# Kernel optimization log

Hardware: AMD Instinct MI355X
Metric: run time of the kernel (lower is better)

The kernel has to match this reference:

```python
"""One inference step of a hybrid decoder layer stack (Hymba-style parallel head groups).

Each layer: x + W_o [ GLA_heads(RMSNorm(x)) ; ConformerConv_groups(RMSNorm(x)) ]  (one combined input
projection whose columns are partitioned between the two mixers, one output projection), then
x + SwiGLU(RMSNorm(x)).  A final RMSNorm ends the trunk.

Inputs:
  x_prompt   (BATCH, SEQ, D_MODEL)         new sequences, positions 0..SEQ-1
  x_sample   (DEC_BATCH, DEC_SEQ, D_MODEL) new tokens at positions PAST_LEN..PAST_LEN+DEC_SEQ-1
  state_gla  (DEPTH, DEC_BATCH, N_HEADS_A, HEAD_K, HEAD_V)  GLA recurrent matrix state
  state_conv (DEPTH, DEC_BATCH, CONV_W-1, D_CONV)           last CONV_W-1 GLU outputs (depthwise conv input)
  weights (leading DEPTH axis except norm_final)
Outputs (tuple):
  y_prompt          (BATCH, SEQ, D_MODEL)
  y_sample          (DEC_BATCH, DEC_SEQ, D_MODEL)
  new_gla_prompt    (DEPTH, BATCH, N_HEADS_A, HEAD_K, HEAD_V)
  new_conv_prompt   (DEPTH, BATCH, CONV_W-1, D_CONV)
  new_gla_sample    (DEPTH, DEC_BATCH, N_HEADS_A, HEAD_K, HEAD_V)
  new_conv_sample   (DEPTH, DEC_BATCH, CONV_W-1, D_CONV)
"""
import jax, jax.numpy as jnp
from jax import lax
import numpy as np

D_MODEL = 2048
BATCH = 4
SEQ = 2048
DEPTH = 1
DEC_BATCH = 128
DEC_SEQ = 1

D_MIX = D_MODEL
D_A = D_MIX // 2
D_CONV = D_MIX - D_A
N_HEADS_A = 4
HEAD_V = D_A // N_HEADS_A
D_K = D_A // 2
HEAD_K = D_K // N_HEADS_A
GATE_RANK = 16
GATE_NORM = 16.0
CHUNK = 16
CONV_W = 31
D_FF = ((8 * D_MODEL // 3 + 255) // 256) * 256
IN_SIZES = (D_K, D_K, D_A, GATE_RANK, D_A, 2 * D_CONV)
IN_COLS = sum(IN_SIZES)
IN_SPLITS = tuple(int(s) for s in np.cumsum(IN_SIZES)[:-1])
RMS_EPS = 1e-6
LN_EPS = 1e-5


def rmsnorm(x, g):
    xf = x.astype(jnp.float32)
    y = xf * lax.rsqrt(jnp.mean(xf * xf, axis=-1, keepdims=True) + RMS_EPS)
    return (y * g.astype(jnp.float32)).astype(x.dtype)


def layernorm(x, g, b):
    xf = x.astype(jnp.float32)
    mu = jnp.mean(xf, axis=-1, keepdims=True)
    xc = xf - mu
    y = xc * lax.rsqrt(jnp.mean(xc * xc, axis=-1, keepdims=True) + LN_EPS)
    return (y * g.astype(jnp.float32) + b.astype(jnp.float32)).astype(x.dtype)


def gla_recurrence(q, k, v, log_a, s0):
    """Per-token gated linear attention S_t = diag(a_t) S_{t-1} + k_t^T v_t, o_t = q_t S_t,
    evaluated in chunks of CHUNK tokens (exact per-token causality inside each chunk).
    q,k,log_a: (B,T,H,DK); v: (B,T,H,DV); s0: (B,H,DK,DV). Returns o (B,T,H,DV) f32, S (B,H,DK,DV) f32."""
    B, T, H, DK = q.shape
    DV = v.shape[-1]
    n = -(-T // CHUNK)
    pad = n * CHUNK - T
    padf = lambda a: jnp.pad(a.astype(jnp.float32), ((0, 0), (0, pad), (0, 0), (0, 0)))
    to_chunks = lambda a: padf(a).reshape(B, n, CHUNK, H, a.shape[-1]).transpose(1, 0, 3, 2, 4)
    qc, kc, vc, gc = to_chunks(q), to_chunks(k), to_chunks(v), to_chunks(log_a)
    causal = jnp.tril(jnp.ones((CHUNK, CHUNK), dtype=bool))[:, :, None]

    def step(S, inp):
        qi, ki, vi, gi = inp
        b = jnp.cumsum(gi, axis=-2)
        diff = b[..., :, None, :] - b[..., None, :, :]
        decay = jnp.exp(jnp.where(causal, diff, -jnp.inf))
        A = jnp.einsum('bhid,bhjd,bhijd->bhij', qi, ki, decay)
        o = jnp.einsum('bhij,bhjv->bhiv', A, vi) + jnp.einsum('bhid,bhdv->bhiv', qi * jnp.exp(b), S)
        b_last = b[..., -1:, :]
        S = jnp.exp(b_last[..., 0, :])[..., None] * S + jnp.einsum(
            'bhjd,bhjv->bhdv', ki * jnp.exp(b_last - b), vi)
        return S, o

    S, o = lax.scan(step, s0.astype(jnp.float32), (qc, kc, vc, gc))
    o = o.transpose(1, 0, 3, 2, 4).reshape(B, n * CHUNK, H, DV)[:, :T]
    return o, S


def causal_depthwise_conv(u, buf, w, b):
    """u: (B,T,C) new rows; buf: (B,CONV_W-1,C) previous rows; w: (CONV_W,C); b: (C,)."""
    full = jnp.concatenate([buf.astype(u.dtype), u], axis=1)
    y = lax.conv_general_dilated(
        full, w.astype(u.dtype)[:, None, :], window_strides=(1,), padding='VALID',
        dimension_numbers=('NWC', 'WIO', 'NWC'), feature_group_count=u.shape[-1])
    return y + b.astype(u.dtype), full[:, -(CONV_W - 1):]


def hybrid_layer(x, s_gla, s_conv, norm_mix, w_in, w_gate_up, b_gate, gla_norm,
                 conv_w, conv_b, conv_ln_g, conv_ln_b, w_out, norm_ffn, w_ffn_in, w_ffn_out):
    B, T, _ = x.shape
    h = rmsnorm(x, norm_mix)
    z = h @ w_in
    q, k, v, g_lr, g_out, u = jnp.split(z, IN_SPLITS, axis=-1)
    q = q.reshape(B, T, N_HEADS_A, HEAD_K) * (HEAD_K ** -0.5)
    k = k.reshape(B, T, N_HEADS_A, HEAD_K)
    v = v.reshape(B, T, N_HEADS_A, HEAD_V)
    gate_logit = (g_lr @ w_gate_up + b_gate).astype(jnp.float32)
    log_a = (jax.nn.log_sigmoid(gate_logit) / GATE_NORM).reshape(B, T, N_HEADS_A, HEAD_K)
    o, S_new = gla_recurrence(q, k, v, log_a, s_gla)
    o = rmsnorm(o, gla_norm) * jax.nn.silu(g_out.reshape(B, T, N_HEADS_A, HEAD_V).astype(jnp.float32))
    o_a = o.reshape(B, T, D_A).astype(x.dtype)
    ua, ug = jnp.split(u, 2, axis=-1)
    glu = ua * jax.nn.sigmoid(ug)
    c, conv_buf_new = causal_depthwise_conv(glu, s_conv, conv_w, conv_b)
    c = jax.nn.silu(layernorm(c, conv_ln_g, conv_ln_b))
    x = x + jnp.concatenate([o_a, c], axis=-1) @ w_out
    hf = rmsnorm(x, norm_ffn) @ w_ffn_in
    f_gate, f_up = jnp.split(hf, 2, axis=-1)
    x = x + (jax.nn.silu(f_gate) * f_up) @ w_ffn_out
    return x, S_new.astype(x.dtype), conv_buf_new.astype(x.dtype)


def setup_inputs(seed: int = 0) -> dict:
    key = jax.random.key(seed)
    ks = jax.random.split(key, 20)
    nrm = lambda k, shape, s: jax.random.normal(k, shape, jnp.float32) * s
    return {
        "x_prompt": nrm(ks[0], (BATCH, SEQ, D_MODEL), 1.0),
        "x_sample": nrm(ks[1], (DEC_BATCH, DEC_SEQ, D_MODEL), 1.0),
        "state_gla": nrm(ks[2], (DEPTH, DEC_BATCH, N_HEADS_A, HEAD_K, HEAD_V), 0.5),
        "state_conv": nrm(ks[3], (DEPTH, DEC_BATCH, CONV_W - 1, D_CONV), 0.5),
        "norm_mix": 1.0 + nrm(ks[4], (DEPTH, D_MODEL), 0.02),
        "w_in": nrm(ks[5], (DEPTH, D_MODEL, IN_COLS), D_MODEL ** -0.5),
        "w_gate_up": nrm(ks[6], (DEPTH, GATE_RANK, D_K), GATE_RANK ** -0.5),
        "b_gate": nrm(ks[7], (DEPTH, D_K), 0.1),
        "gla_norm": 1.0 + nrm(ks[8], (DEPTH, HEAD_V), 0.02),
        "conv_w": nrm(ks[9], (DEPTH, CONV_W, D_CONV), CONV_W ** -0.5),
        "conv_b": nrm(ks[10], (DEPTH, D_CONV), 0.01),
        "conv_ln_g": 1.0 + nrm(ks[11], (DEPTH, D_CONV), 0.02),
        "conv_ln_b": nrm(ks[12], (DEPTH, D_CONV), 0.01),
        "w_out": nrm(ks[13], (DEPTH, D_MIX, D_MODEL), D_MIX ** -0.5),
        "norm_ffn": 1.0 + nrm(ks[14], (DEPTH, D_MODEL), 0.02),
        "w_ffn_in": nrm(ks[15], (DEPTH, D_MODEL, 2 * D_FF), D_MODEL ** -0.5),
        "w_ffn_out": nrm(ks[16], (DEPTH, D_FF, D_MODEL), D_FF ** -0.5),
        "norm_final": 1.0 + nrm(ks[17], (D_MODEL,), 0.02),
    }


def reference(x_prompt, x_sample, state_gla, state_conv, norm_mix, w_in, w_gate_up, b_gate,
              gla_norm, conv_w, conv_b, conv_ln_g, conv_ln_b, w_out, norm_ffn, w_ffn_in,
              w_ffn_out, norm_final):
    yp, ys = x_prompt, x_sample
    bp = x_prompt.shape[0]
    gla_p, conv_p, gla_s, conv_s = [], [], [], []
    for l in range(DEPTH):
        params = (norm_mix[l], w_in[l], w_gate_up[l], b_gate[l], gla_norm[l], conv_w[l], conv_b[l],
                  conv_ln_g[l], conv_ln_b[l], w_out[l], norm_ffn[l], w_ffn_in[l], w_ffn_out[l])
        s0 = jnp.zeros((bp, N_HEADS_A, HEAD_K, HEAD_V), jnp.float32)
        c0 = jnp.zeros((bp, CONV_W - 1, D_CONV), x_prompt.dtype)
        yp, sp, cp = hybrid_layer(yp, s0, c0, *params)
        ys, ss, cs = hybrid_layer(ys, state_gla[l], state_conv[l], *params)
        gla_p.append(sp)
        conv_p.append(cp)
        gla_s.append(ss)
        conv_s.append(cs)
    yp = rmsnorm(yp, norm_final)
    ys = rmsnorm(ys, norm_final)
    return (yp, ys, jnp.stack(gla_p), jnp.stack(conv_p), jnp.stack(gla_s), jnp.stack(conv_s))
```

## Files before the change

### kernel.hip

```cpp
#include <hip/hip_runtime.h>
#include <cstdio>
#include <cstdint>
constexpr int PG8_DUMMY = 0;
namespace pg8 {
#define PG8_LAS __attribute__((address_space(3)))
typedef unsigned short bf16_t;
typedef short bf16x8 __attribute__((ext_vector_type(8)));
typedef float f32x4 __attribute__((ext_vector_type(4)));
typedef unsigned u32x4 __attribute__((ext_vector_type(4)));
constexpr int BM = 256, BK = 64, HALF = 128, HTB = HALF * BK * 2  , STAGE_BYTES = 8 * HTB, NXCD = 8, WGM = 8;

__host__ __device__ __forceinline__ int lds_byte(int r, int c) { const int st = (r >> 4) * 2 + (c >> 5), rr = r & 15, cc = c & 31, ob = rr * 64 + cc * 2; return st * 1024 + (ob ^ (((ob >> 9) & 1) << 5)); }
__host__ __device__ __forceinline__ void stage_rc(int b, int& R, int& C) { const int st = b / 1024, sb = b % 1024, swz = sb ^ (((sb >> 9) & 1) << 5); R = (st >> 1) * 16 + swz / 64; C = (st & 1) * 32 + (swz % 64) / 2; }
__host__ __device__ __forceinline__ int perm32(int rho) { const int n = rho >> 4, i = rho & 15; return 8 * (i >> 2) + 4 * n + (i & 3); }

struct Unit { int pm, pn; };
struct Gemm { const bf16_t* A; const bf16_t* Bt; int M, N, K; };

struct StaticOrder {
    int nM, nN, nwg, G, c;
    __host__ __device__ void init(int M, int N, int G_, int c_) { nM = M / BM; nN = N / BM; nwg = nM * nN; G = G_; c = c_; }
    __host__ __device__ bool next(int i, Unit& u) const {
        const long L = (long)i * G + c; if (L >= nwg) return false;
        int wgid = (int)L; { const int q = nwg / NXCD, r = nwg % NXCD, xcd = wgid % NXCD, off = wgid / NXCD; wgid = (xcd < r ? xcd * (q + 1) : r * (q + 1) + (xcd - r) * q) + off; }
// ... 261 lines not shown
    const unsigned G = gridDim.x * gridDim.y * gridDim.z;
    unsigned sum, cnt, mine, sp = 0u;
    for (;;) {
        sum = 0u; cnt = 0u; mine = 0u;
#pragma unroll
        for (unsigned j = 0; j < 16; ++j) { const unsigned c = xb_ld(&bar[XB_XCNT(j)]); sum += c; cnt += (c > 0u) ? 1u : 0u; mine = (j == x) ? c : mine; }
        if (sum == G) break;
        __builtin_amdgcn_s_sleep(1);
        if ((++sp & 255u) == 0u) { if (xb_ld(&bar[XB_TMO])) break; if (sp > XB_SPIN_CAP) { atomicAdd(&bar[XB_TMO], 1u); break; } }
    }
    nloc = mine > 0u ? mine : 1u; nx = cnt > 0u ? cnt : 1u;
}

__device__ __forceinline__ void xcd_barrier(const XcdBarrier& b) {
    asm volatile("s_waitcnt vmcnt(0)" ::: "memory");
    __syncthreads();
    if (threadIdx.x == 0) {
        unsigned* bar = b.bar;
        __builtin_amdgcn_s_waitcnt(0);
        unsigned nloc = b.st[0], nx = b.st[1];
        if (nloc == 0u) { xcd_barrier_complete(bar, b.x, nloc, nx); b.st[0] = nloc; b.st[1] = nx; }
        const unsigned old = xb_add(&bar[XB_XSUB(b.x)], 1u);
        const unsigned gen = old / nloc;
        if (old + 1u == (gen + 1u) * nloc) {
            __builtin_amdgcn_fence(__ATOMIC_RELEASE, "agent");
            asm volatile("s_waitcnt vmcnt(0)" ::: "memory");
            const unsigned og = xb_add(&bar[XB_TOP], 1u);
            const unsigned tg = og / nx;
            if (og + 1u == (tg + 1u) * nx) xb_add(&bar[XB_TOPGEN], 1u);
            else XB_SPIN(xb_ld(&bar[XB_TOPGEN]) == tg, bar);
            __builtin_amdgcn_fence(__ATOMIC_ACQUIRE, "agent");
            xb_add(&bar[XB_XGEN(b.x)], 1u);
            asm volatile("s_waitcnt vmcnt(0)" ::: "memory");
        } else {
            XB_SPIN(xb_ld(&bar[XB_XGEN(b.x)]) == gen, bar);
            __builtin_amdgcn_fence(__ATOMIC_ACQUIRE, "agent");
            asm volatile("s_waitcnt vmcnt(0)" ::: "memory");
        }
    }
    __syncthreads();
}
struct Args { const float* in[18]; float* out; unsigned char* ws; int ph_lo, ph_hi; };
#define P_xp (A.in[0])
#define P_xs (A.in[1])
#define P_sgla (A.in[2])
#define P_sconv (A.in[3])
#define P_norm_mix (A.in[4])
#define P_w_in (A.in[5])
#define P_wgu (A.in[6])
#define P_bgate (A.in[7])
#define P_gla_norm (A.in[8])
#define P_conv_w (A.in[9])
#define P_conv_b (A.in[10])
#define P_ln_g (A.in[11])
#define P_ln_b (A.in[12])
#define P_w_out (A.in[13])
#define P_norm_ffn (A.in[14])
#define P_w_ffn_in (A.in[15])
#define P_w_ffn_out (A.in[16])
#define P_norm_final (A.in[17])
#define P_W1t ((bf16*)(A.ws + WS_W1))
#define P_W2t ((bf16*)(A.ws + WS_W2))
#define P_W3t ((bf16*)(A.ws + WS_W3))
#define P_W4t ((bf16*)(A.ws + WS_W4))
#define P_H ((bf16*)(A.ws + WS_H))
#define P_Z ((bf16*)(A.ws + WS_Z))
#define P_MIX ((bf16*)(A.ws + WS_MIX))
#define P_HID ((bf16*)(A.ws + WS_HID))
#define P_QT ((bf16*)(A.ws + WS_QT))
#define P_KH ((bf16*)(A.ws + WS_KH))
#define P_VT ((bf16*)(A.ws + WS_VT))
#define P_out (A.out)
#define P_O32 ((float*)((unsigned char*)A.out + DO_O32))
#define P_AM ((bf16*)((unsigned char*)A.out + DO_AM))
#define P_DCb ((float*)((unsigned char*)A.out + DO_DC))

struct Frame {
    LAS unsigned char* lds;
    volatile LAS unsigned* MISC;
    gu32* ctl;
    int tid, lane, wave, vcu, G;
};
__device__ __forceinline__ float wave_sum(float v) {
#pragma unroll
    for (int o = 1; o < 64; o <<= 1) v += __shfl_xor(v, o);
    return v;
}
__device__ __forceinline__ float dot4(f32x4 a, f32x4 b) { return (a.x * b.x + a.y * b.y) + (a.z * b.z + a.w * b.w); }

template <int MAP> __device__ __forceinline__ int srccol(int n) {
    if (MAP == 1) return n < 2048 ? n : (n < 5120 ? n + 16 : (n < 5136 ? n - 3072 : -1));
    if (MAP == 3) { const int t = n >> 8, r = n & 255; return r < 128 ? 128 * t + r : DFF + 128 * t + (r - 128); }
    return n;
}
template <int MAP> __device__ __forceinline__ void p0_transpose_item(const float* W, int K, int Nsrc, int Ndst, bf16* WT, LAS float* scr, int item, int lane) {
    const int nblk = Ndst / 32, kb = item / nblk, nb = item % nblk, k0 = 64 * kb, n0 = 32 * nb;
    const int sc = srccol<MAP>(n0 + (lane & 31));
    const float* src = W + (size_t)k0 * Nsrc + (sc >= 0 ? sc : 0);
#pragma unroll 8
    for (int i = 0; i < 32; ++i) { const int kk = 2 * i + (lane >> 5); const float v = src[(size_t)kk * Nsrc]; scr[kk * 33 + (lane & 31)] = sc >= 0 ? v : 0.f; }
    LDS_WAIT(); asm volatile("" ::: "memory");
    const int c = lane & 7;
#pragma unroll
    for (int j = 0; j < 4; ++j) { const int n = (lane >> 3) + 8 * j; const LAS float* s = scr + (8 * c) * 33 + n;
        v4u o; o.x = pk2(s[0 * 33], s[1 * 33]); o.y = pk2(s[2 * 33], s[3 * 33]); o.z = pk2(s[4 * 33], s[5 * 33]); o.w = pk2(s[6 * 33], s[7 * 33]);
        *(GAS v4u*)(WT + (size_t)(n0 + n) * K + k0 + 8 * c) = o; }
    LDS_WAIT(); asm volatile("" ::: "memory");
}
__device__ __forceinline__ void rms_row_to_bf16(const float* xrow, const float* gain, bf16* orow, int lane) {
    const GAS f32x4* xr = (const GAS f32x4*)xrow + lane; const GAS f32x4* gr = (const GAS f32x4*)gain + lane;
    f32x4 v[8]; float s = 0.f;
#pragma unroll
    for (int j = 0; j < 8; ++j) { v[j] = xr[64 * j]; s += dot4(v[j], v[j]); }
    const float rstd = 1.0f / sqrtf(wave_sum(s) * (1.f / DM) + RMS_EPS);
    GAS v2u* o8 = (GAS v2u*)orow + lane;
#pragma unroll
    for (int j = 0; j < 8; ++j) { const f32x4 g = gr[64 * j]; v2u o; o.x = pk2(v[j].x * rstd * g.x, v[j].y * rstd * g.y); o.y = pk2(v[j].z * rstd * g.z, v[j].w * rstd * g.w); o8[64 * j] = o; }
}
__device__ __forceinline__ void rms_row_inplace(float* xrow, const float* gain, int lane) {
    GAS f32x4* xr = (GAS f32x4*)xrow + lane; const GAS f32x4* gr = (const GAS f32x4*)gain + lane;
    f32x4 v[8]; float s = 0.f;
#pragma unroll
    for (int j = 0; j < 8; ++j) { v[j] = xr[64 * j]; s += dot4(v[j], v[j]); }
    const float rstd = 1.0f / sqrtf(wave_sum(s) * (1.f / DM) + RMS_EPS);
#pragma unroll
    for (int j = 0; j < 8; ++j) { const f32x4 g = gr[64 * j]; xr[64 * j] = v[j] * rstd * g; }
}
__device__ __forceinline__ void p0_prologue(Frame& F, const Args& A) {
    LAS float* scr = (LAS float*)(F.lds + RING_OFF + F.wave * 16384);
    const int gw = F.vcu * NWAVES + F.wave, NGW = F.G * NWAVES;
    constexpr int I_1 = (DM / 64) * (N1P / 32), I_2 = (DM / 64) * (DM / 32), I_3 = (DM / 64) * (2 * DFF / 32), I_4 = (DFF / 64) * (DM / 32);
    constexpr int NITEMS = I_1 + I_2 + I_3 + I_4;
    for (int it = gw; it < NITEMS; it += NGW) {
        int r = it;
        if (r < I_1) { p0_transpose_item<1>(P_w_in, DM, N1, N1P, P_W1t, scr, r, F.lane); continue; } r -= I_1;
        if (r < I_2) { p0_transpose_item<0>(P_w_out, DM, DM, DM, P_W2t, scr, r, F.lane); continue; } r -= I_2;
        if (r < I_3) { p0_transpose_item<3>(P_w_ffn_in, DM, 2 * DFF, 2 * DFF, P_W3t, scr, r, F.lane); continue; } r -= I_3;
        p0_transpose_item<0>(P_w_ffn_out, DFF, DM, DM, P_W4t, scr, r, F.lane);
    }
    for (int m = gw; m < MPAD; m += NGW) {
        if (m < MR) rms_row_to_bf16(m < MP ? P_xp + (size_t)m * DM : P_xs + (size_t)(m - MP) * DM, P_norm_mix, P_H + (size_t)m * DM, F.lane);
        else { GAS v4u* o = (GAS v4u*)(P_H + (size_t)m * DM) + F.lane;
#pragma unroll
            for (int j = 0; j < 4; ++j) o[64 * j] = (v4u){0u, 0u, 0u, 0u}; }
    }
}

__device__ __forceinline__ void gla_prep_unit(Frame& F, const Args& A, int bh, int c) {
    const int tid = F.tid, b = bh >> 2, h = bh & 3, row0 = b * SEQ + c * CH;
    LAS float* GL = (LAS float*)(F.lds + RING_OFF);
    LAS float* BL = (LAS float*)(F.lds + RING_OFF + 4608);
    LAS bf16* QS = (LAS bf16*)(F.lds + RING_OFF + 8192);
    LAS bf16* KS = (LAS bf16*)(F.lds + RING_OFF + 25600);
    const size_t uc = (size_t)bh * NCH + c;
    for (int e = tid; e < CH * GR; e += NWAVES * 64) { const int i = e >> 4, r = e & 15; GL[i * 17 + r] = bf2f(P_Z[(size_t)(row0 + i) * N1P + ZGL + r]); }
    const int d = tid & 127, g = tid >> 7;
    float wg[16];
#pragma unroll
    for (int r = 0; r < 16; ++r) wg[r] = P_wgu[r * DK + h * HK + d];
    const float bg = P_bgate[h * HK + d];
    __syncthreads();
    float bcum[16]; float run = 0.f;
#pragma unroll
    for (int ii = 0; ii < 16; ++ii) { const int i = g * 16 + ii; float x = bg;
#pragma unroll
        for (int r = 0; r < 16; ++r) x += GL[i * 17 + r] * wg[r];
        run += logsigmoid_f(x) * (1.0f / 16.0f); bcum[ii] = run; }
    BL[g * 128 + d] = run;
    __syncthreads();
    float off = 0.f, tot = 0.f;
#pragma unroll
    for (int gg = 0; gg < 4; ++gg) { const float t = BL[gg * 128 + d]; off += (gg < g) ? t : 0.f; tot += t; }
    const float scale = 0.08838834764831845f;
    const int d5 = d & 31, pd = (d & ~31) + 8 * ((d5 >> 2) & 3) + 4 * (d5 >> 4) + (d5 & 3);
    unsigned khw[8];
#pragma unroll
    for (int ii = 0; ii < 16; ++ii) { const int i = g * 16 + ii; const float bb = bcum[ii] + off;
        const bf16* zr = P_Z + (size_t)(row0 + i) * N1P;
        const float q = bf2f(zr[ZQ + h * HK + d]) * scale * __expf(bb);
        const float kv = bf2f(zr[ZK + h * HK + d]);
        const unsigned qb = f2bf(q), ktb = f2bf(kv * __expf(-bb)), khb = f2bf(kv * __expf(tot - bb));
        QS[i * 136 + d] = (bf16)qb; KS[i * 136 + d] = (bf16)ktb;
        P_QT[(uc * 64 + i) * 128 + pd] = (bf16)qb;
        if (ii & 1) khw[ii >> 1] |= khb << 16; else khw[ii >> 1] = khb; }
    { GAS v4u* kp = (GAS v4u*)(P_KH + (uc * 128 + d) * 64 + g * 16);
      kp[0] = (v4u){khw[0], khw[1], khw[2], khw[3]}; kp[1] = (v4u){khw[4], khw[5], khw[6], khw[7]}; }
    if (g == 0) P_DCb[uc * 128 + d] = __expf(tot);
    { const int n = tid & 255, jh = tid >> 8; unsigned vw[16];
#pragma unroll
      for (int jj = 0; jj < 32; ++jj) { const unsigned v = P_Z[(size_t)(row0 + 32 * jh + jj) * N1P + ZV + h * HV + n];
          if (jj & 1) vw[jj >> 1] |= v << 16; else vw[jj >> 1] = v; }
      GAS v4u* vp = (GAS v4u*)(P_VT + (uc * 256 + n) * 64 + 32 * jh);
#pragma unroll
      for (int k = 0; k < 4; ++k) vp[k] = (v4u){vw[4 * k], vw[4 * k + 1], vw[4 * k + 2], vw[4 * k + 3]}; }
    __syncthreads();
    { const int fr = F.lane & 15, fq = F.lane >> 4;
#pragma unroll
      for (int tt = 0; tt < 2; ++tt) { const int id = 2 * F.wave + tt, it = id >> 2, jt = id & 3;
          f32x4 acc = (f32x4){0.f, 0.f, 0.f, 0.f};
          if (jt <= it) {
#pragma unroll
              for (int s = 0; s < 4; ++s) { const bf16x8 a = *(const LAS bf16x8*)(KS + (jt * 16 + fr) * 136 + 32 * s + 8 * fq); const bf16x8 bq = *(const LAS bf16x8*)(QS + (it * 16 + fr) * 136 + 32 * s + 8 * fq);
                  acc = __builtin_amdgcn_mfma_f32_16x16x32_bf16(a, bq, acc, 0, 0, 0); } }
          const int i = it * 16 + fr, j0 = jt * 16 + 4 * fq;
#pragma unroll
          for (int r = 0; r < 4; ++r) if (j0 + r > i) acc[r] = 0.f;
          v2u o; o.x = pk2(acc[0], acc[1]); o.y = pk2(acc[2], acc[3]);
          *(GAS v2u*)(P_AM + (uc * 64 + i) * 64 + j0) = o; } }
    __syncthreads();
}
__device__ __forceinline__ void ln_silu_row(const LAS float* cs, const float* lng, const float* lnb, bf16* orow, int lane) {
    f32x4 x[4]; float s = 0.f;
#pragma unroll
    for (int j = 0; j < 4; ++j) { x[j] = *(const LAS f32x4*)(cs + 256 * j + 4 * lane); s += (x[j].x + x[j].y) + (x[j].z + x[j].w); }
    const float mean = wave_sum(s) * (1.f / DC_); float q = 0.f;
#pragma unroll
    for (int j = 0; j < 4; ++j) { x[j] = x[j] - mean; q += dot4(x[j], x[j]); }
    const float rstd = 1.0f / sqrtf(wave_sum(q) * (1.f / DC_) + LN_EPS);
#pragma unroll
    for (int j = 0; j < 4; ++j) { const f32x4 g = *(const GAS f32x4*)(lng + 256 * j + 4 * lane), bb = *(const GAS f32x4*)(lnb + 256 * j + 4 * lane);
        const f32x4 y = x[j] * rstd * g + bb; v2u o; o.x = pk2(silu_f(y.x), silu_f(y.y)); o.y = pk2(silu_f(y.z), silu_f(y.w));
        *(GAS v2u*)(orow + 256 * j + 4 * lane) = o; }
}
__device__ __forceinline__ void conv_prompt_unit(Frame& F, const Args& A, int b, int tb) {
    LAS float* CS = (LAS float*)(F.lds + RING_OFF);
    const int t0 = tb * 16;
#pragma unroll 1
    for (int pass = 0; pass < 2; ++pass) { const int c = F.tid + 512 * pass;
        float wt[31];
#pragma unroll
        for (int w = 0; w < 31; ++w) wt[w] = P_conv_w[w * DC_ + c];
        const float bias = P_conv_b[c];
        float g[46];
#pragma unroll
        for (int r = 0; r < 46; ++r) { const int t = t0 - 30 + r, tc = t < 0 ? 0 : t; const bf16* zr = P_Z + (size_t)(b * SEQ + tc) * N1P;
            const float v = bf2f(zr[ZUA + c]) * sigmoid_f(bf2f(zr[ZUG + c])); g[r] = t >= 0 ? v : 0.f; }
#pragma unroll
        for (int tt = 0; tt < 16; ++tt) { float acc = bias;
#pragma unroll
            for (int w = 0; w < 31; ++w) acc += g[tt + w] * wt[w];
            CS[tt * 1024 + c] = acc; }
        if (tb == SEQ / 16 - 1) {
#pragma unroll
            for (int rr = 0; rr < 30; ++rr) P_out[O_CP + ((size_t)b * 30 + rr) * DC_ + c] = g[rr + 16]; }
    }
    __syncthreads();
#pragma unroll
    for (int k = 0; k < 2; ++k) { const int tt = 2 * F.wave + k; ln_silu_row(CS + tt * 1024, P_ln_g, P_ln_b, P_MIX + (size_t)(b * SEQ + t0 + tt) * DM + DA, F.lane); }
    __syncthreads();
}
__device__ __forceinline__ void conv_sample_unit(Frame& F, const Args& A, int b) {
    LAS float* CS = (LAS float*)(F.lds + RING_OFF);
    const bf16* zr = P_Z + (size_t)(MP + b) * N1P;
#pragma unroll 1
    for (int pass = 0; pass < 2; ++pass) { const int c = F.tid + 512 * pass;
        float acc = P_conv_b[c];
#pragma unroll
        for (int w = 0; w < 30; ++w) { const float v = P_sconv[((size_t)b * 30 + w) * DC_ + c]; acc += v * P_conv_w[w * DC_ + c]; if (w >= 1) P_out[O_CS + ((size_t)b * 30 + (w - 1)) * DC_ + c] = v; }
        const float gl = bf2f(zr[ZUA + c]) * sigmoid_f(bf2f(zr[ZUG + c]));
        acc += gl * P_conv_w[30 * DC_ + c]; P_out[O_CS + ((size_t)b * 30 + 29) * DC_ + c] = gl;
        CS[c] = acc; }
    __syncthreads();
    if (F.wave == 0) ln_silu_row(CS, P_ln_g, P_ln_b, P_MIX + (size_t)(MP + b) * DM + DA, F.lane);
    __syncthreads();
}
__device__ __forceinline__ void gla_sample_item(Frame& F, const Args& A, int item) {
    const int b = item >> 2, h = item & 3, tid = F.tid;
    LAS float* AD = (LAS float*)(F.lds + RING_OFF);
    LAS float* KD = AD + 128; LAS float* QD = AD + 256; LAS float* VD = AD + 384;
    LAS float* OP = AD + 640;
    const bf16* zr = P_Z + (size_t)(MP + b) * N1P;
    if (tid < 128) { const int d = tid; float x = P_bgate[h * HK + d];
#pragma unroll
        for (int r = 0; r < 16; ++r) x += bf2f(zr[ZGL + r]) * P_wgu[r * DK + h * HK + d];
        AD[d] = __expf(logsigmoid_f(x) * (1.0f / 16.0f)); KD[d] = bf2f(zr[ZK + h * HK + d]); QD[d] = bf2f(zr[ZQ + h * HK + d]) * 0.08838834764831845f; }
    else if (tid < 384) { const int n = tid - 128; VD[n] = bf2f(zr[ZV + h * HV + n]); }
    __syncthreads();
    const int n4 = 4 * F.lane; const f32x4 v4 = *(const LAS f32x4*)(VD + n4);
    const float* Sin = P_sgla + (size_t)(b * NH + h) * HK * HV; float* Sout = P_out + O_GS + (size_t)(b * NH + h) * HK * HV;
    f32x4 oacc = (f32x4){0.f, 0.f, 0.f, 0.f};
#pragma unroll 4
    for (int dd = 0; dd < 16; ++dd) { const int d = 16 * F.wave + dd; const f32x4 s = *(const GAS f32x4*)(Sin + (size_t)d * HV + n4);
        const f32x4 sn = s * AD[d] + v4 * KD[d]; *(GAS f32x4*)(Sout + (size_t)d * HV + n4) = sn; oacc += sn * QD[d]; }
    *(LAS f32x4*)(OP + F.wave * 256 + n4) = oacc;
    __syncthreads();
    if (F.wave == 0) { f32x4 o4 = (f32x4){0.f, 0.f, 0.f, 0.f};
#pragma unroll
        for (int w = 0; w < 8; ++w) o4 += *(const LAS f32x4*)(OP + w * 256 + n4);
        const float rstd = 1.0f / sqrtf(wave_sum(dot4(o4, o4)) * (1.f / HV) + RMS_EPS);
        const f32x4 gn = *(const GAS f32x4*)(P_gla_norm + n4); const v2u go = *(const GAS v2u*)(zr + ZGO + h * HV + n4);
        v2u o; o.x = pk2(o4.x * rstd * gn.x * silu_f(bflo(go.x)), o4.y * rstd * gn.y * silu_f(bfhi(go.x))); o.y = pk2(o4.z * rstd * gn.z * silu_f(bflo(go.y)), o4.w * rstd * gn.w * silu_f(bfhi(go.y)));
        *(GAS v2u*)(P_MIX + (size_t)(MP + b) * DM + h * HV + n4) = o; }
    __syncthreads();
}

__device__ __forceinline__ void gla_seq_item(Frame& F, const Args& A, int item) {
    const int bh = item >> 4, n0 = (item & 15) * 16, b = bh >> 2, h = bh & 3, fr = F.lane & 15, fq = F.lane >> 4;
    f32x4 S[8];
#pragma unroll
    for (int dt = 0; dt < 8; ++dt) S[dt] = (f32x4){0.f, 0.f, 0.f, 0.f};
#pragma unroll 1
    for (int c = 0; c < NCH; ++c) {
        const size_t uc = (size_t)bh * NCH + c;
        const bf16* AMc = P_AM + uc * 64 * 64; const bf16* VTc = P_VT + uc * 256 * 64; const bf16* QTc = P_QT + uc * 64 * 128; const bf16* KHc = P_KH + uc * 128 * 64; const float* DCc = P_DCb + uc * 128;
        bf16x8 vt[2];
#pragma unroll
        for (int ks = 0; ks < 2; ++ks) vt[ks] = *(const GAS bf16x8*)(VTc + (n0 + fr) * 64 + 32 * ks + 8 * fq);
        f32x4 o[4];
#pragma unroll
        for (int m = 0; m < 4; ++m) { o[m] = (f32x4){0.f, 0.f, 0.f, 0.f};
#pragma unroll
            for (int ks = 0; ks < 2; ++ks) { const bf16x8 a = *(const GAS bf16x8*)(AMc + (16 * m + fr) * 64 + 32 * ks + 8 * fq); o[m] = __builtin_amdgcn_mfma_f32_16x16x32_bf16(a, vt[ks], o[m], 0, 0, 0); } }
        bf16x8 sb[4];
#pragma unroll
        for (int s = 0; s < 4; ++s) { v4u w; w.x = pk2(S[2 * s][0], S[2 * s][1]); w.y = pk2(S[2 * s][2], S[2 * s][3]); w.z = pk2(S[2 * s + 1][0], S[2 * s + 1][1]); w.w = pk2(S[2 * s + 1][2], S[2 * s + 1][3]); sb[s] = __builtin_bit_cast(bf16x8, w); }
#pragma unroll
        for (int m = 0; m < 4; ++m)
#pragma unroll
            for (int s = 0; s < 4; ++s) { const bf16x8 a = *(const GAS bf16x8*)(QTc + (16 * m + fr) * 128 + 32 * s + 8 * fq); o[m] = __builtin_amdgcn_mfma_f32_16x16x32_bf16(a, sb[s], o[m], 0, 0, 0); }
#pragma unroll
        for (int m = 0; m < 4; ++m)
#pragma unroll
            for (int r = 0; r < 4; ++r) P_O32[(size_t)(b * SEQ + c * CH + 16 * m + 4 * fq + r) * DA + h * HV + n0 + fr] = o[m][r];
#pragma unroll
        for (int dt = 0; dt < 8; ++dt) { const f32x4 dc = *(const GAS f32x4*)(DCc + 16 * dt + 4 * fq); S[dt] = S[dt] * dc;
#pragma unroll
            for (int ks = 0; ks < 2; ++ks) { const bf16x8 a = *(const GAS bf16x8*)(KHc + (16 * dt + fr) * 64 + 32 * ks + 8 * fq); S[dt] = __builtin_amdgcn_mfma_f32_16x16x32_bf16(a, vt[ks], S[dt], 0, 0, 0); } }
    }
#pragma unroll
    for (int dt = 0; dt < 8; ++dt)
#pragma unroll
        for (int r = 0; r < 4; ++r) P_out[O_GP + ((size_t)bh * HK + 16 * dt + 4 * fq + r) * HV + n0 + fr] = S[dt][r];
}
__device__ __forceinline__ void gla_onorm_item(Frame& F, const Args& A, int row, int h) {
    const int n4 = 4 * F.lane;
    const f32x4 o4 = *(const GAS f32x4*)(P_O32 + (size_t)row * DA + h * HV + n4);
    const float rstd = 1.0f / sqrtf(wave_sum(dot4(o4, o4)) * (1.f / HV) + RMS_EPS);
    const f32x4 gn = *(const GAS f32x4*)(P_gla_norm + n4); const v2u go = *(const GAS v2u*)(P_Z + (size_t)row * N1P + ZGO + h * HV + n4);
    v2u o; o.x = pk2(o4.x * rstd * gn.x * silu_f(bflo(go.x)), o4.y * rstd * gn.y * silu_f(bfhi(go.x))); o.y = pk2(o4.z * rstd * gn.z * silu_f(bflo(go.y)), o4.w * rstd * gn.w * silu_f(bfhi(go.y)));
    *(GAS v2u*)(P_MIX + (size_t)row * DM + h * HV + n4) = o;
}

#ifndef MK_N_LAUNCHES
#define MK_N_LAUNCHES 1
#endif
constexpr int N_PHASES = 10;
constexpr int N_LAUNCHES = MK_N_LAUNCHES;
__global__ void __launch_bounds__(NWAVES * 64, 2) hymba_fwd(Args args) {
    extern __shared__ __attribute__((aligned(16))) unsigned char lds[];
    Frame F;
    F.lds = (LAS unsigned char*)lds;
    F.MISC = (volatile LAS unsigned*)(F.lds + MISC_OFF);
    F.tid = threadIdx.x; F.lane = F.tid & 63; F.wave = __builtin_amdgcn_readfirstlane(F.tid >> 6);
    F.G = gridDim.x; { const int bx = blockIdx.x; F.vcu = (F.G % 8 == 0) ? (bx % 8) * (F.G / 8) + bx / 8 : bx; }
    const Args& A = args;
    F.ctl = (gu32*)(args.ws + WS_CTL);
    for (int u = F.tid; u < (LDS_BYTES - LDSCTL_OFF) / 4; u += NWAVES * 64) ((LAS unsigned*)(F.lds + LDSCTL_OFF))[u] = 0u;
    __syncthreads();
    XcdBarrier bar; bar.bar = (unsigned*)(F.ctl + CW_BAR); bar.x = 0; bar.st = nullptr;
    if (N_LAUNCHES == 1) bar = xcd_barrier_post((unsigned*)(F.ctl + CW_BAR), F.MISC + 8);
    const int lo = args.ph_lo, hi = args.ph_hi;
#ifndef P2A_MASK
#define P2A_MASK 15
#endif
#ifndef PH_MASK
#define PH_MASK 0x3ff
#endif
#define IN(k) (((PH_MASK >> (k)) & 1) && lo <= (k) && (k) < hi)
#define SEAM(k) do { if (IN(k) && IN((k) + 1)) xcd_barrier(bar); } while (0)
    const int gw = F.vcu * NWAVES + F.wave, NGW = F.G * NWAVES;

    if (IN(0)) { p0_prologue(F, A); }
    SEAM(0);
    if (IN(1)) {
        pg8::Gemm g{P_H, P_W1t, MPAD, N1P, DM}; pg8::StaticOrder S; S.init(MPAD, N1P, F.G, (int)blockIdx.x);
        pg8::EpiStoreBf16 E{P_Z, N1P};
        pg8::gemm_phase<pg8::EpiStoreBf16, pg8::StaticOrder, true, true>(F.lds + RING_OFF, g, S, E);
    }
    SEAM(1);
    if (IN(2)) {
        constexpr int U_PREP = NB * NH * NCH, U_CONVP = NB * (SEQ / 16), U_CONVS = MS, U_GLAS = MS * NH;
        if (P2A_MASK & 1) { for (int r = F.vcu; r < U_GLAS; r += F.G) gla_sample_item(F, A, r); }
        if (P2A_MASK & 2) { for (int r = F.vcu; r < U_PREP; r += F.G) gla_prep_unit(F, A, r / NCH, r % NCH); }
        if (P2A_MASK & 4) { for (int r = F.vcu; r < U_CONVP; r += F.G) conv_prompt_unit(F, A, r / (SEQ / 16), r % (SEQ / 16)); }
        if (P2A_MASK & 8) { for (int r = F.G - 1 - F.vcu; r < U_CONVS; r += F.G) conv_sample_unit(F, A, r); }
    }
    SEAM(2);
    if (IN(3)) {
        if (F.wave == 0) { for (int it = F.vcu; it < NB * NH * 16; it += F.G) gla_seq_item(F, A, it); }
    }
    SEAM(3);
    if (IN(4)) { for (int it = gw; it < MP * NH; it += NGW) gla_onorm_item(F, A, it >> 2, it & 3); }
    SEAM(4);
    if (IN(5)) {
        pg8::Gemm g{P_MIX, P_W2t, MPAD, DM, DM}; pg8::StaticOrder S; S.init(MPAD, DM, F.G, (int)blockIdx.x);
        pg8::EpiResF32 E{P_xp, P_xs, P_out, DM, MP, MR};
        pg8::gemm_phase<pg8::EpiResF32, pg8::StaticOrder, true, true>(F.lds + RING_OFF, g, S, E);
    }
    SEAM(5);
    if (IN(6)) { for (int m = gw; m < MR; m += NGW) rms_row_to_bf16(P_out + (size_t)m * DM, P_norm_ffn, P_H + (size_t)m * DM, F.lane); }
    SEAM(6);
    if (IN(7)) {
        pg8::Gemm g{P_H, P_W3t, MPAD, 2 * DFF, DM}; pg8::StaticOrder S; S.init(MPAD, 2 * DFF, F.G, (int)blockIdx.x);
        pg8::EpiSwiglu E{P_HID, DFF};
        pg8::gemm_phase<pg8::EpiSwiglu, pg8::StaticOrder, true, true>(F.lds + RING_OFF, g, S, E);
    }
    SEAM(7);
    if (IN(8)) {
        pg8::Gemm g{P_HID, P_W4t, MPAD, DM, DFF}; pg8::StaticOrder S; S.init(MPAD, DM, F.G, (int)blockIdx.x);
        pg8::EpiResF32 E{P_out, P_out, P_out, DM, MR, MR};
        pg8::gemm_phase<pg8::EpiResF32, pg8::StaticOrder, true, true>(F.lds + RING_OFF, g, S, E);
    }
    SEAM(8);
    if (IN(9)) { for (int m = gw; m < MR; m += NGW) rms_row_inplace(P_out + (size_t)m * DM, P_norm_final, F.lane); }
#undef IN
#undef SEAM
}

extern "C" void kernel_launch(void* const* d_in, const int* in_sizes, int n_in, void* d_out, int out_size, void* d_ws, size_t ws_size, hipStream_t stream) {
    static int grid = 0;
    if (grid == 0) {
        if (n_in != 18 || in_sizes[0] != MP * DM || (size_t)out_size != O_END || ws_size < WS_END) {
            fprintf(stderr, "kernel_launch: shape mismatch: n_in %d in0 %d out %d ws %zu (need %zu); nothing launched\n", n_in, n_in > 0 ? in_sizes[0] : -1, out_size, ws_size, (size_t)WS_END); grid = -1; return; }
        int dev = 0, cus = 0, per_cu = 0;
        if (hipGetDevice(&dev) != hipSuccess || hipDeviceGetAttribute(&cus, hipDeviceAttributeMultiprocessorCount, dev) != hipSuccess) { grid = -1; return; }
        if (hipFuncSetAttribute((const void*)hymba_fwd, hipFuncAttributeMaxDynamicSharedMemorySize, LDS_BYTES) != hipSuccess) { fprintf(stderr, "kernel_launch: hipFuncSetAttribute failed\n"); grid = -1; return; }
        if (hipOccupancyMaxActiveBlocksPerMultiprocessor(&per_cu, (const void*)hymba_fwd, NWAVES * 64, LDS_BYTES) != hipSuccess || per_cu < 1)
            fprintf(stderr, "kernel_launch: note: occupancy query reports %d workgroups per CU\n", per_cu);
        (void)hipGetLastError();
        grid = cus;
    }
    if (grid < 0) return;
    if (N_LAUNCHES == 1) { if (hipMemsetAsync((char*)d_ws + WS_CTL, 0, CTL_ZERO_BYTES, stream) != hipSuccess) return; }
    Args a{};
    for (int i = 0; i < 18; ++i) a.in[i] = (const float*)d_in[i];
    a.out = (float*)d_out; a.ws = (unsigned char*)d_ws;
    for (int li = 0; li < N_LAUNCHES; ++li) {
        a.ph_lo = (N_LAUNCHES == 1) ? 0 : li; a.ph_hi = (N_LAUNCHES == 1) ? N_PHASES : li + 1;
        hipLaunchKernelGGL(hymba_fwd, dim3(grid), dim3(NWAVES * 64), LDS_BYTES, stream, a);
        const hipError_t le = hipPeekAtLastError();
        if (le != hipSuccess) { fprintf(stderr, "kernel_launch: launch %d failed: %s\n", li, hipGetErrorName(le)); break; }
    }
}
```

Measured before the change: 1.229 ms.

## Vectorize phase-2 loads: stage GLA prep tiles in LDS, restructure depthwise conv

GLA prep now loads its Q/K/V/gate rows for the chunk with 16-byte vector loads into LDS, then reads them from LDS. Q^T is written back with vector stores after the barrier, replacing scattered 2-byte global accesses. The prompt conv now processes two channels per thread in one pass, streaming each input row into 16 accumulators instead of buffering a 46-row window. Its conv state tail moves to a separate row-wise item. Sample conv and sample GLA use f32x2 loads and prefetch state before the barrier. Debug macros for repeating phases are also added, defaulting off.

```diff
diff --git a/kernel.hip b/kernel.hip
--- a/kernel.hip
+++ b/kernel.hip
@@ -437,8 +437,25 @@
     LAS float* BL = (LAS float*)(F.lds + RING_OFF + 4608);
     LAS bf16* QS = (LAS bf16*)(F.lds + RING_OFF + 8192);
     LAS bf16* KS = (LAS bf16*)(F.lds + RING_OFF + 25600);
+    LAS bf16* VR = (LAS bf16*)(F.lds + RING_OFF + 43008);
     const size_t uc = (size_t)bh * NCH + c;
-    for (int e = tid; e < CH * GR; e += NWAVES * 64) { const int i = e >> 4, r = e & 15; GL[i * 17 + r] = bf2f(P_Z[(size_t)(row0 + i) * N1P + ZGL + r]); }
+    const bf16* Zc = P_Z + (size_t)row0 * N1P;
+    {
+        v4u pq[2], pk[2], pv[4];
+#pragma unroll
+        for (int k = 0; k < 2; ++k) { const int p = tid + 512 * k, i = p >> 4, ch = p & 15;
+            pq[k] = *(const GAS v4u*)(Zc + (size_t)i * N1P + ZQ + h * HK + 8 * ch); pk[k] = *(const GAS v4u*)(Zc + (size_t)i * N1P + ZK + h * HK + 8 * ch); }
+#pragma unroll
+        for (int k = 0; k < 4; ++k) { const int p = tid + 512 * k, i = p >> 5, ch = p & 31; pv[k] = *(const GAS v4u*)(Zc + (size_t)i * N1P + ZV + h * HV + 8 * ch); }
+        v4u pg = (v4u){0u, 0u, 0u, 0u};
+        if (tid < 128) pg = *(const GAS v4u*)(Zc + (size_t)(tid >> 1) * N1P + ZGL + 8 * (tid & 1));
+#pragma unroll
+        for (int k = 0; k < 2; ++k) { const int p = tid + 512 * k, i = p >> 4, ch = p & 15; *(LAS v4u*)(QS + i * 136 + 8 * ch) = pq[k]; *(LAS v4u*)(KS + i * 136 + 8 * ch) = pk[k]; }
+#pragma unroll
+        for (int k = 0; k < 4; ++k) { const int p = tid + 512 * k, i = p >> 5, ch = p & 31; *(LAS v4u*)(VR + i * 264 + 8 * ch) = pv[k]; }
+        if (tid < 128) { LAS float* gp = GL + (tid >> 1) * 17 + 8 * (tid & 1);
+            gp[0] = bflo(pg.x); gp[1] = bfhi(pg.x); gp[2] = bflo(pg.y); gp[3] = bfhi(pg.y); gp[4] = bflo(pg.z); gp[5] = bfhi(pg.z); gp[6] = bflo(pg.w); gp[7] = bfhi(pg.w); }
+    }
     const int d = tid & 127, g = tid >> 7;
     float wg[16];
 #pragma unroll
@@ -457,28 +474,31 @@
 #pragma unroll
     for (int gg = 0; gg < 4; ++gg) { const float t = BL[gg * 128 + d]; off += (gg < g) ? t : 0.f; tot += t; }
     const float scale = 0.08838834764831845f;
-    const int d5 = d & 31, pd = (d & ~31) + 8 * ((d5 >> 2) & 3) + 4 * (d5 >> 4) + (d5 & 3);
     unsigned khw[8];
 #pragma unroll
     for (int ii = 0; ii < 16; ++ii) { const int i = g * 16 + ii; const float bb = bcum[ii] + off;
-        const bf16* zr = P_Z + (size_t)(row0 + i) * N1P;
-        const float q = bf2f(zr[ZQ + h * HK + d]) * scale * __expf(bb);
-        const float kv = bf2f(zr[ZK + h * HK + d]);
+        const float q = bf2f(QS[i * 136 + d]) * scale * __expf(bb);
+        const float kv = bf2f(KS[i * 136 + d]);
         const unsigned qb = f2bf(q), ktb = f2bf(kv * __expf(-bb)), khb = f2bf(kv * __expf(tot - bb));
         QS[i * 136 + d] = (bf16)qb; KS[i * 136 + d] = (bf16)ktb;
-        P_QT[(uc * 64 + i) * 128 + pd] = (bf16)qb;
         if (ii & 1) khw[ii >> 1] |= khb << 16; else khw[ii >> 1] = khb; }
     { GAS v4u* kp = (GAS v4u*)(P_KH + (uc * 128 + d) * 64 + g * 16);
       kp[0] = (v4u){khw[0], khw[1], khw[2], khw[3]}; kp[1] = (v4u){khw[4], khw[5], khw[6], khw[7]}; }
     if (g == 0) P_DCb[uc * 128 + d] = __expf(tot);
     { const int n = tid & 255, jh = tid >> 8; unsigned vw[16];
 #pragma unroll
-      for (int jj = 0; jj < 32; ++jj) { const unsigned v = P_Z[(size_t)(row0 + 32 * jh + jj) * N1P + ZV + h * HV + n];
+      for (int jj = 0; jj < 32; ++jj) { const unsigned v = VR[(32 * jh + jj) * 264 + n];
           if (jj & 1) vw[jj >> 1] |= v << 16; else vw[jj >> 1] = v; }
       GAS v4u* vp = (GAS v4u*)(P_VT + (uc * 256 + n) * 64 + 32 * jh);
 #pragma unroll
       for (int k = 0; k < 4; ++k) vp[k] = (v4u){vw[4 * k], vw[4 * k + 1], vw[4 * k + 2], vw[4 * k + 3]}; }
     __syncthreads();
+    {
+#pragma unroll
+        for (int k = 0; k < 2; ++k) { const int p = tid + 512 * k, i = p >> 4, s = (p >> 2) & 3, fq = p & 3;
+            const v2u lo = *(const LAS v2u*)(QS + i * 136 + 32 * s + 4 * fq), hi = *(const LAS v2u*)(QS + i * 136 + 32 * s + 16 + 4 * fq);
+            *(GAS v4u*)(P_QT + (uc * 64 + i) * 128 + 32 * s + 8 * fq) = (v4u){lo.x, lo.y, hi.x, hi.y}; }
+    }
     { const int fr = F.lane & 15, fq = F.lane >> 4;
 #pragma unroll
       for (int tt = 0; tt < 2; ++tt) { const int id = 2 * F.wave + tt, it = id >> 2, jt = id & 3;
@@ -509,42 +529,52 @@
 }
 __device__ __forceinline__ void conv_prompt_unit(Frame& F, const Args& A, int b, int tb) {
     LAS float* CS = (LAS float*)(F.lds + RING_OFF);
-    const int t0 = tb * 16;
-#pragma unroll 1
-    for (int pass = 0; pass < 2; ++pass) { const int c = F.tid + 512 * pass;
-        float wt[31];
-#pragma unroll
-        for (int w = 0; w < 31; ++w) wt[w] = P_conv_w[w * DC_ + c];
-        const float bias = P_conv_b[c];
-        float g[46];
-#pragma unroll
-        for (int r = 0; r < 46; ++r) { const int t = t0 - 30 + r, tc = t < 0 ? 0 : t; const bf16* zr = P_Z + (size_t)(b * SEQ + tc) * N1P;
-            const float v = bf2f(zr[ZUA + c]) * sigmoid_f(bf2f(zr[ZUG + c])); g[r] = t >= 0 ? v : 0.f; }
-#pragma unroll
-        for (int tt = 0; tt < 16; ++tt) { float acc = bias;
-#pragma unroll
-            for (int w = 0; w < 31; ++w) acc += g[tt + w] * wt[w];
-            CS[tt * 1024 + c] = acc; }
-        if (tb == SEQ / 16 - 1) {
-#pragma unroll
-            for (int rr = 0; rr < 30; ++rr) P_out[O_CP + ((size_t)b * 30 + rr) * DC_ + c] = g[rr + 16]; }
-    }
+    const int t0 = tb * 16, c = 2 * F.tid;
+    f32x2 wt[31];
+#pragma unroll
+    for (int w = 0; w < 31; ++w) wt[w] = *(const GAS f32x2*)(P_conv_w + w * DC_ + c);
+    const f32x2 bias = *(const GAS f32x2*)(P_conv_b + c);
+    f32x2 acc[16];
+#pragma unroll
+    for (int tt = 0; tt < 16; ++tt) acc[tt] = bias;
+#pragma unroll
+    for (int r = 0; r < 46; ++r) { const int t = t0 - 30 + r, tc = t < 0 ? 0 : t; const bf16* zr = P_Z + (size_t)(b * SEQ + tc) * N1P;
+        const unsigned ua = *(const GAS unsigned*)(zr + ZUA + c), ug = *(const GAS unsigned*)(zr + ZUG + c);
+        const float m = t >= 0 ? 1.f : 0.f;
+        f32x2 g; g.x = m * bflo(ua) * sigmoid_f(bflo(ug)); g.y = m * bfhi(ua) * sigmoid_f(bfhi(ug));
+#pragma unroll
+        for (int tt = 0; tt < 16; ++tt) { if (r - tt >= 0 && r - tt < 31) acc[tt] += g * wt[(r - tt >= 0 && r - tt < 31) ? r - tt : 0]; }
+        if ((r & 3) == 3) { asm volatile("" ::: "memory"); __builtin_amdgcn_sched_barrier(0); }
+    }
+#pragma unroll
+    for (int tt = 0; tt < 16; ++tt) *(LAS f32x2*)(CS + tt * 1024 + c) = acc[tt];
     __syncthreads();
 #pragma unroll
     for (int k = 0; k < 2; ++k) { const int tt = 2 * F.wave + k; ln_silu_row(CS + tt * 1024, P_ln_g, P_ln_b, P_MIX + (size_t)(b * SEQ + t0 + tt) * DM + DA, F.lane); }
     __syncthreads();
+}
+__device__ __forceinline__ void conv_state_prompt_row(Frame& F, const Args& A, int b, int rr) {
+    const bf16* zr = P_Z + (size_t)(b * SEQ + SEQ - 30 + rr) * N1P; float* orow = P_out + O_CP + ((size_t)b * 30 + rr) * DC_;
+#pragma unroll
+    for (int j = 0; j < 4; ++j) { const int c = 256 * j + 4 * F.lane; const v2u ua = *(const GAS v2u*)(zr + ZUA + c), ug = *(const GAS v2u*)(zr + ZUG + c);
+        f32x4 g; g.x = bflo(ua.x) * sigmoid_f(bflo(ug.x)); g.y = bfhi(ua.x) * sigmoid_f(bfhi(ug.x)); g.z = bflo(ua.y) * sigmoid_f(bflo(ug.y)); g.w = bfhi(ua.y) * sigmoid_f(bfhi(ug.y));
+        *(GAS f32x4*)(orow + c) = g; }
 }
 __device__ __forceinline__ void conv_sample_unit(Frame& F, const Args& A, int b) {
     LAS float* CS = (LAS float*)(F.lds + RING_OFF);
     const bf16* zr = P_Z + (size_t)(MP + b) * N1P;
-#pragma unroll 1
-    for (int pass = 0; pass < 2; ++pass) { const int c = F.tid + 512 * pass;
-        float acc = P_conv_b[c];
-#pragma unroll
-        for (int w = 0; w < 30; ++w) { const float v = P_sconv[((size_t)b * 30 + w) * DC_ + c]; acc += v * P_conv_w[w * DC_ + c]; if (w >= 1) P_out[O_CS + ((size_t)b * 30 + (w - 1)) * DC_ + c] = v; }
-        const float gl = bf2f(zr[ZUA + c]) * sigmoid_f(bf2f(zr[ZUG + c]));
-        acc += gl * P_conv_w[30 * DC_ + c]; P_out[O_CS + ((size_t)b * 30 + 29) * DC_ + c] = gl;
-        CS[c] = acc; }
+    const int c = 2 * F.tid;
+    f32x2 acc = *(const GAS f32x2*)(P_conv_b + c);
+    f32x2 hv[30];
+#pragma unroll
+    for (int w = 0; w < 30; ++w) hv[w] = *(const GAS f32x2*)(P_sconv + ((size_t)b * 30 + w) * DC_ + c);
+    const unsigned ua = *(const GAS unsigned*)(zr + ZUA + c), ug = *(const GAS unsigned*)(zr + ZUG + c);
+#pragma unroll
+    for (int w = 0; w < 30; ++w) { acc += hv[w] * *(const GAS f32x2*)(P_conv_w + w * DC_ + c); if (w >= 1) *(GAS f32x2*)(P_out + O_CS + ((size_t)b * 30 + (w - 1)) * DC_ + c) = hv[w]; }
+    f32x2 gl; gl.x = bflo(ua) * sigmoid_f(bflo(ug)); gl.y = bfhi(ua) * sigmoid_f(bfhi(ug));
+    acc += gl * *(const GAS f32x2*)(P_conv_w + 30 * DC_ + c);
+    *(GAS f32x2*)(P_out + O_CS + ((size_t)b * 30 + 29) * DC_ + c) = gl;
+    *(LAS f32x2*)(CS + c) = acc;
     __syncthreads();
     if (F.wave == 0) ln_silu_row(CS, P_ln_g, P_ln_b, P_MIX + (size_t)(MP + b) * DM + DA, F.lane);
     __syncthreads();
@@ -555,18 +585,22 @@
     LAS float* KD = AD + 128; LAS float* QD = AD + 256; LAS float* VD = AD + 384;
     LAS float* OP = AD + 640;
     const bf16* zr = P_Z + (size_t)(MP + b) * N1P;
+    const int n4 = 4 * F.lane;
+    const float* Sin = P_sgla + (size_t)(b * NH + h) * HK * HV; float* Sout = P_out + O_GS + (size_t)(b * NH + h) * HK * HV;
+    f32x4 s[16];
+#pragma unroll
+    for (int dd = 0; dd < 16; ++dd) s[dd] = *(const GAS f32x4*)(Sin + (size_t)(16 * F.wave + dd) * HV + n4);
     if (tid < 128) { const int d = tid; float x = P_bgate[h * HK + d];
 #pragma unroll
         for (int r = 0; r < 16; ++r) x += bf2f(zr[ZGL + r]) * P_wgu[r * DK + h * HK + d];
         AD[d] = __expf(logsigmoid_f(x) * (1.0f / 16.0f)); KD[d] = bf2f(zr[ZK + h * HK + d]); QD[d] = bf2f(zr[ZQ + h * HK + d]) * 0.08838834764831845f; }
     else if (tid < 384) { const int n = tid - 128; VD[n] = bf2f(zr[ZV + h * HV + n]); }
     __syncthreads();
-    const int n4 = 4 * F.lane; const f32x4 v4 = *(const LAS f32x4*)(VD + n4);
-    const float* Sin = P_sgla + (size_t)(b * NH + h) * HK * HV; float* Sout = P_out + O_GS + (size_t)(b * NH + h) * HK * HV;
+    const f32x4 v4 = *(const LAS f32x4*)(VD + n4);
     f32x4 oacc = (f32x4){0.f, 0.f, 0.f, 0.f};
-#pragma unroll 4
-    for (int dd = 0; dd < 16; ++dd) { const int d = 16 * F.wave + dd; const f32x4 s = *(const GAS f32x4*)(Sin + (size_t)d * HV + n4);
-        const f32x4 sn = s * AD[d] + v4 * KD[d]; *(GAS f32x4*)(Sout + (size_t)d * HV + n4) = sn; oacc += sn * QD[d]; }
+#pragma unroll
+    for (int dd = 0; dd < 16; ++dd) { const int d = 16 * F.wave + dd;
+        const f32x4 sn = s[dd] * AD[d] + v4 * KD[d]; *(GAS f32x4*)(Sout + (size_t)d * HV + n4) = sn; oacc += sn * QD[d]; }
     *(LAS f32x4*)(OP + F.wave * 256 + n4) = oacc;
     __syncthreads();
     if (F.wave == 0) { f32x4 o4 = (f32x4){0.f, 0.f, 0.f, 0.f};
@@ -578,7 +612,6 @@
         *(GAS v2u*)(P_MIX + (size_t)(MP + b) * DM + h * HV + n4) = o; }
     __syncthreads();
 }
-
 __device__ __forceinline__ void gla_seq_item(Frame& F, const Args& A, int item) {
     const int bh = item >> 4, n0 = (item & 15) * 16, b = bh >> 2, h = bh & 3, fr = F.lane & 15, fq = F.lane >> 4;
     f32x4 S[8];
@@ -645,6 +678,13 @@
     XcdBarrier bar; bar.bar = (unsigned*)(F.ctl + CW_BAR); bar.x = 0; bar.st = nullptr;
     if (N_LAUNCHES == 1) bar = xcd_barrier_post((unsigned*)(F.ctl + CW_BAR), F.MISC + 8);
     const int lo = args.ph_lo, hi = args.ph_hi;
+#ifndef REP_MASK
+#define REP_MASK 0
+#endif
+#define REPS(k) (((REP_MASK >> (k)) & 1) ? 2 : 1)
+#ifndef P2A_REP
+#define P2A_REP 0
+#endif
 #ifndef P2A_MASK
 #define P2A_MASK 15
 #endif
@@ -655,49 +695,50 @@
 #define SEAM(k) do { if (IN(k) && IN((k) + 1)) xcd_barrier(bar); } while (0)
     const int gw = F.vcu * NWAVES + F.wave, NGW = F.G * NWAVES;
 
-    if (IN(0)) { p0_prologue(F, A); }
+    if (IN(0)) for (int rep_ = 0; rep_ < REPS(0); ++rep_) { p0_prologue(F, A); }
     SEAM(0);
-    if (IN(1)) {
+    if (IN(1)) for (int rep_ = 0; rep_ < REPS(1); ++rep_) {
         pg8::Gemm g{P_H, P_W1t, MPAD, N1P, DM}; pg8::StaticOrder S; S.init(MPAD, N1P, F.G, (int)blockIdx.x);
         pg8::EpiStoreBf16 E{P_Z, N1P};
         pg8::gemm_phase<pg8::EpiStoreBf16, pg8::StaticOrder, true, true>(F.lds + RING_OFF, g, S, E);
     }
     SEAM(1);
-    if (IN(2)) {
+    if (IN(2)) for (int rep_ = 0; rep_ < REPS(2); ++rep_) {
         constexpr int U_PREP = NB * NH * NCH, U_CONVP = NB * (SEQ / 16), U_CONVS = MS, U_GLAS = MS * NH;
-        if (P2A_MASK & 1) { for (int r = F.vcu; r < U_GLAS; r += F.G) gla_sample_item(F, A, r); }
-        if (P2A_MASK & 2) { for (int r = F.vcu; r < U_PREP; r += F.G) gla_prep_unit(F, A, r / NCH, r % NCH); }
-        if (P2A_MASK & 4) { for (int r = F.vcu; r < U_CONVP; r += F.G) conv_prompt_unit(F, A, r / (SEQ / 16), r % (SEQ / 16)); }
-        if (P2A_MASK & 8) { for (int r = F.G - 1 - F.vcu; r < U_CONVS; r += F.G) conv_sample_unit(F, A, r); }
+        for (int q_ = 0; q_ < ((P2A_REP & 1) ? 2 : 1); ++q_) if (P2A_MASK & 1) { for (int r = F.vcu; r < U_GLAS; r += F.G) gla_sample_item(F, A, r); }
+        for (int q_ = 0; q_ < ((P2A_REP & 2) ? 2 : 1); ++q_) if (P2A_MASK & 2) { for (int r = F.vcu; r < U_PREP; r += F.G) gla_prep_unit(F, A, r / NCH, r % NCH); }
+        for (int q_ = 0; q_ < ((P2A_REP & 4) ? 2 : 1); ++q_) if (P2A_MASK & 4) { for (int r = F.vcu; r < U_CONVP; r += F.G) conv_prompt_unit(F, A, r / (SEQ / 16), r % (SEQ / 16)); }
+        { const int gw2 = F.vcu * NWAVES + F.wave; for (int r = gw2; r < NB * 30; r += F.G * NWAVES) conv_state_prompt_row(F, A, r / 30, r % 30); }
+        for (int q_ = 0; q_ < ((P2A_REP & 8) ? 2 : 1); ++q_) if (P2A_MASK & 8) { for (int r = F.G - 1 - F.vcu; r < U_CONVS; r += F.G) conv_sample_unit(F, A, r); }
     }
     SEAM(2);
-    if (IN(3)) {
+    if (IN(3)) for (int rep_ = 0; rep_ < REPS(3); ++rep_) {
         if (F.wave == 0) { for (int it = F.vcu; it < NB * NH * 16; it += F.G) gla_seq_item(F, A, it); }
     }
     SEAM(3);
-    if (IN(4)) { for (int it = gw; it < MP * NH; it += NGW) gla_onorm_item(F, A, it >> 2, it & 3); }
+    if (IN(4)) for (int rep_ = 0; rep_ < REPS(4); ++rep_) { for (int it = gw; it < MP * NH; it += NGW) gla_onorm_item(F, A, it >> 2, it & 3); }
     SEAM(4);
-    if (IN(5)) {
+    if (IN(5)) for (int rep_ = 0; rep_ < REPS(5); ++rep_) {
         pg8::Gemm g{P_MIX, P_W2t, MPAD, DM, DM}; pg8::StaticOrder S; S.init(MPAD, DM, F.G, (int)blockIdx.x);
         pg8::EpiResF32 E{P_xp, P_xs, P_out, DM, MP, MR};
         pg8::gemm_phase<pg8::EpiResF32, pg8::StaticOrder, true, true>(F.lds + RING_OFF, g, S, E);
     }
     SEAM(5);
-    if (IN(6)) { for (int m = gw; m < MR; m += NGW) rms_row_to_bf16(P_out + (size_t)m * DM, P_norm_ffn, P_H + (size_t)m * DM, F.lane); }
+    if (IN(6)) for (int rep_ = 0; rep_ < REPS(6); ++rep_) { for (int m = gw; m < MR; m += NGW) rms_row_to_bf16(P_out + (size_t)m * DM, P_norm_ffn, P_H + (size_t)m * DM, F.lane); }
     SEAM(6);
-    if (IN(7)) {
+    if (IN(7)) for (int rep_ = 0; rep_ < REPS(7); ++rep_) {
         pg8::Gemm g{P_H, P_W3t, MPAD, 2 * DFF, DM}; pg8::StaticOrder S; S.init(MPAD, 2 * DFF, F.G, (int)blockIdx.x);
         pg8::EpiSwiglu E{P_HID, DFF};
         pg8::gemm_phase<pg8::EpiSwiglu, pg8::StaticOrder, true, true>(F.lds + RING_OFF, g, S, E);
     }
     SEAM(7);
-    if (IN(8)) {
+    if (IN(8)) for (int rep_ = 0; rep_ < REPS(8); ++rep_) {
         pg8::Gemm g{P_HID, P_W4t, MPAD, DM, DFF}; pg8::StaticOrder S; S.init(MPAD, DM, F.G, (int)blockIdx.x);
         pg8::EpiResF32 E{P_out, P_out, P_out, DM, MR, MR};
         pg8::gemm_phase<pg8::EpiResF32, pg8::StaticOrder, true, true>(F.lds + RING_OFF, g, S, E);
     }
     SEAM(8);
-    if (IN(9)) { for (int m = gw; m < MR; m += NGW) rms_row_inplace(P_out + (size_t)m * DM, P_norm_final, F.lane); }
+    if (IN(9)) for (int rep_ = 0; rep_ < REPS(9); ++rep_) { for (int m = gw; m < MR; m += NGW) rms_row_inplace(P_out + (size_t)m * DM, P_norm_final, F.lane); }
 #undef IN
 #undef SEAM
 }
```

Measured after the change: 1.171 ms. 4.7% less time.
